# Kernel tuning notes

Hardware: AMD Instinct MI355X
Metric: run time of the kernel (lower is better)

The kernel has to match this reference:

```python
import jax, jax.numpy as jnp
from jax import lax

D_MODEL = 1024
BATCH = 8
SEQ = 4096
DEPTH = 2

GRID_W = 64
CTX_LEN = 256
N_EVEN = (DEPTH + 1) // 2
N_ODD = DEPTH // 2
RMS_EPS = 1e-6

HEAD_DIM = 64
CONV_CH = D_MODEL // 2
CONV_K = 3
ATT_Q_HEADS = (D_MODEL // 2) // HEAD_DIM
ATT_KV_HEADS = ATT_Q_HEADS // 4
ATT_GROUP = ATT_Q_HEADS // ATT_KV_HEADS
ATT_Q_DIM = ATT_Q_HEADS * HEAD_DIM
ATT_KV_DIM = ATT_KV_HEADS * HEAD_DIM
IN_SPLITS = (CONV_CH, 2 * CONV_CH, 3 * CONV_CH, 3 * CONV_CH + ATT_Q_DIM, 3 * CONV_CH + ATT_Q_DIM + ATT_KV_DIM)
IN_PROJ_DIM = 3 * CONV_CH + ATT_Q_DIM + 2 * ATT_KV_DIM
Q_BLOCK = 128
ATT_SCALE = HEAD_DIM ** -0.5
ROPE_THETA = 10000.0
ROPE_AXIS_DIM = HEAD_DIM // 2

RWKV_HEAD = 64
RWKV_HEADS = D_MODEL // RWKV_HEAD
DECAY_LORA = 64
ICLR_LORA = 64
GATE_LORA = 128
GN_EPS = 64e-5
L2_EPS = 1e-12

PEER_HEADS = 8
PEER_NKEYS = 128
PEER_EXPERTS = PEER_NKEYS * PEER_NKEYS
PEER_TOPK = 16
PEER_QDIM = 256
PEER_HALF = PEER_QDIM // 2
PEER_CHUNK = 128


def rms_norm(x, gain):
    xf = x.astype(jnp.float32)
    y = xf * lax.rsqrt(jnp.mean(xf * xf, axis=-1, keepdims=True) + RMS_EPS)
    return (y * gain.astype(jnp.float32)).astype(x.dtype)


def modulate(x, shift, scale):
    return x * (1 + scale) + shift


def rope_2d_tables(seq_len):
    t = jnp.arange(seq_len, dtype=jnp.int32)
    row = (t // GRID_W).astype(jnp.float32)
    col = (t % GRID_W).astype(jnp.float32)
    inv_freq = ROPE_THETA ** (-jnp.arange(0, ROPE_AXIS_DIM, 2, dtype=jnp.float32) / ROPE_AXIS_DIM)
    ang = jnp.concatenate([row[:, None] * inv_freq, col[:, None] * inv_freq], axis=-1)
    return jnp.cos(ang), jnp.sin(ang)


def apply_rope(x, cos, sin):
    shp = x.shape
    xf = x.astype(jnp.float32).reshape(shp[:-1] + (shp[-1] // 2, 2))
    x1, x2 = xf[..., 0], xf[..., 1]
    bshape = (cos.shape[0],) + (1,) * (x.ndim - 3) + (cos.shape[1],)
    c, s = cos.reshape(bshape), sin.reshape(bshape)
    out = jnp.stack([x1 * c - x2 * s, x1 * s + x2 * c], axis=-1)
    return out.reshape(shp).astype(x.dtype)


def short_conv(x, w):
    T = x.shape[1]
    pad = CONV_K // 2
    xp = jnp.pad(x, ((0, 0), (pad, pad), (0, 0)))
    return sum(xp[:, j:j + T] * w[j] for j in range(CONV_K))


def block_attention(q, k, v):
    B, T = q.shape[:2]
    nb = T // Q_BLOCK
    qb = jnp.moveaxis(q.reshape(B, nb, Q_BLOCK, ATT_KV_HEADS, ATT_GROUP, HEAD_DIM), 1, 0)

    def one_block(qblk):
        s = jnp.einsum('bqkgd,bskd->bkgqs', qblk, k, preferred_element_type=jnp.float32) * ATT_SCALE
        p = jax.nn.softmax(s, axis=-1).astype(v.dtype)
        return jnp.einsum('bkgqs,bskd->bqkgd', p, v)

    out = lax.map(one_block, qb)
    return jnp.moveaxis(out, 0, 1).reshape(B, T, ATT_Q_DIM)


def conv_attn_mixer(xn_c, xn_l, w_in, conv_w, q_gain, k_gain, w_out, rope_cos, rope_sin, need_ctx_out):
    B, S, _ = xn_l.shape
    L = xn_c.shape[1]
    h_l, gb_l, gc_l, q_l, k_l, v_l = jnp.split(xn_l @ w_in, IN_SPLITS, axis=-1)
    h_c, gb_c, gc_c, q_c, k_c, v_c = jnp.split(xn_c @ w_in, IN_SPLITS, axis=-1)
    k_l = apply_rope(rms_norm(k_l.reshape(B, S, ATT_KV_HEADS, HEAD_DIM), k_gain), rope_cos, rope_sin)
    k_c = rms_norm(k_c.reshape(B, L, ATT_KV_HEADS, HEAD_DIM), k_gain)
    v_l = v_l.reshape(B, S, ATT_KV_HEADS, HEAD_DIM)
    v_c = v_c.reshape(B, L, ATT_KV_HEADS, HEAD_DIM)
    q_l = apply_rope(rms_norm(q_l.reshape(B, S, ATT_Q_HEADS, HEAD_DIM), q_gain), rope_cos, rope_sin)
    att_l = block_attention(q_l.reshape(B, S, ATT_KV_HEADS, ATT_GROUP, HEAD_DIM),
                            jnp.concatenate([k_c, k_l], axis=1), jnp.concatenate([v_c, v_l], axis=1))
    conv_l = gb_l * short_conv(gc_l * h_l, conv_w)
    y_l = jnp.concatenate([conv_l, att_l], axis=-1) @ w_out
    y_c = None
    if need_ctx_out:
        q_c = rms_norm(q_c.reshape(B, L, ATT_Q_HEADS, HEAD_DIM), q_gain)
        att_c = block_attention(q_c.reshape(B, L, ATT_KV_HEADS, ATT_GROUP, HEAD_DIM), k_c, v_c)
        conv_c = gb_c * short_conv(gc_c * h_c, conv_w)
        y_c = jnp.concatenate([conv_c, att_c], axis=-1) @ w_out
    return y_l, y_c


def shift_latent(x):
    B, S, D = x.shape
    rows = S // GRID_W
    q = D // 4
    g = x.reshape(B, rows, GRID_W, D)
    left = jnp.pad(g[:, :, :-1, 0:q], ((0, 0), (0, 0), (1, 0), (0, 0)))
    right = jnp.pad(g[:, :, 1:, q:2 * q], ((0, 0), (0, 0), (0, 1), (0, 0)))
    up = jnp.pad(g[:, :-1, :, 2 * q:3 * q], ((0, 0), (1, 0), (0, 0), (0, 0)))
    down = jnp.pad(g[:, 1:, :, 3 * q:], ((0, 0), (0, 1), (0, 0), (0, 0)))
    return jnp.concatenate([left, right, up, down], axis=-1).reshape(B, S, D)


def shift_context(x):
    h = x.shape[-1] // 2
    prev = jnp.pad(x[:, :-1, :h], ((0, 0), (1, 0), (0, 0)))
    nxt = jnp.pad(x[:, 1:, h:], ((0, 0), (0, 1), (0, 0)))
    return jnp.concatenate([prev, nxt], axis=-1)


def _heads(t):
    return t.reshape(t.shape[0], t.shape[1], RWKV_HEADS, RWKV_HEAD)


def rwkv_project(xn, shifted, mu, w_r, w_k, w_v, g1, g2, k_k, k_a, w0, w1, w2, a0, a1, a2):
    f32 = jnp.float32
    xx = shifted - xn
    xr, xw, xk, xv, xa, xg = [xn + xx * mu[m] for m in range(6)]
    r = xr @ w_r
    k = xk @ w_k
    v = xv @ w_v
    g = jax.nn.sigmoid(xg @ g1) @ g2
    kk = _heads((k * k_k).astype(f32))
    kk = kk * lax.rsqrt(jnp.sum(kk * kk, axis=-1, keepdims=True) + L2_EPS)
    per_dir = []
    for d in range(2):
        logw = -jax.nn.softplus(-(w0[d] + jnp.tanh(xw @ w1[d]) @ w2[d]).astype(f32)) - 0.5
        decay = jnp.exp(-jnp.exp(logw))
        a = jax.nn.sigmoid((a0[d] + (xa @ a1[d]) @ a2[d]).astype(f32))
        kd = k.astype(f32) * (1 + (a - 1) * k_a)
        per_dir.append((_heads(decay), _heads(a), _heads(kd)))
    return _heads(r.astype(f32)), _heads(v.astype(f32)), g, kk, per_dir


def wkv_scan(r, decay, k, v, kk, a, state0, reverse, need_out):
    tm = lambda t: jnp.swapaxes(t, 0, 1)

    def step(S, inp):
        r_t, w_t, k_t, v_t, kk_t, a_t = inp
        sa = jnp.einsum('bhij,bhj->bhi', S, -kk_t)
        S = S * w_t[:, :, None, :] + sa[..., :, None] * (kk_t * a_t)[..., None, :] + v_t[..., :, None] * k_t[..., None, :]
        y = jnp.einsum('bhij,bhj->bhi', S, r_t) if need_out else None
        return S, y

    s_fin, ys = lax.scan(step, state0, (tm(r), tm(decay), tm(k), tm(v), tm(kk), tm(a)), reverse=reverse)
    return s_fin, (tm(ys) if need_out else None)


def rwkv7_bidir(xn_c, xn_l, mu, w_r, w_k, w_v, w_o, g1, g2, k_k, k_a, r_k, w0, w1, w2, a0, a1, a2, gn_w, gn_b, need_ctx_out):
    r_c, v_c, g_c, kk_c, dirs_c = rwkv_project(xn_c, shift_context(xn_c), mu, w_r, w_k, w_v, g1, g2, k_k, k_a, w0, w1, w2, a0, a1, a2)
    r_l, v_l, g_l, kk_l, dirs_l = rwkv_project(xn_l, shift_latent(xn_l), mu, w_r, w_k, w_v, g1, g2, k_k, k_a, w0, w1, w2, a0, a1, a2)
    B = xn_l.shape[0]
    state0 = jnp.zeros((B, RWKV_HEADS, RWKV_HEAD, RWKV_HEAD), jnp.float32)
    ys_l, ys_c = [], []
    for d, rev in enumerate((False, True)):
        dec_c, a_c, kd_c = dirs_c[d]
        s_ctx, y_cd = wkv_scan(r_c, dec_c, kd_c, v_c, kk_c, a_c, state0, rev, need_ctx_out)
        dec_l, a_l, kd_l = dirs_l[d]
        _, y_ld = wkv_scan(r_l, dec_l, kd_l, v_l, kk_l, a_l, s_ctx, rev, True)
        ys_l.append(y_ld)
        ys_c.append(y_cd)

    def readout(y_sum, r, v, g, k_sum):
        Bq, Tq = y_sum.shape[:2]
        mean = jnp.mean(y_sum, axis=-1, keepdims=True)
        var = jnp.mean(jnp.square(y_sum - mean), axis=-1, keepdims=True)
        yn = ((y_sum - mean) * lax.rsqrt(var + GN_EPS)).reshape(Bq, Tq, D_MODEL) * gn_w + gn_b
        bonus = (jnp.sum(r * k_sum * r_k, axis=-1, keepdims=True) * v).reshape(Bq, Tq, D_MODEL)
        return ((yn + bonus).astype(g.dtype) * g) @ w_o

    y_l = readout(ys_l[0] + ys_l[1], r_l, v_l, g_l, dirs_l[0][2] + dirs_l[1][2])
    y_c = None
    if need_ctx_out:
        y_c = readout(ys_c[0] + ys_c[1], r_c, v_c, g_c, dirs_c[0][2] + dirs_c[1][2])
    return y_l, y_c


def peer_ffn(xn, w_q, sub_keys, u_tab, v_tab):
    B, T, D = xn.shape
    chunks = xn.reshape(-1, PEER_CHUNK, D)

    def chunk_fn(xc):
        n = xc.shape[0]
        q = (xc @ w_q).reshape(n, PEER_HEADS, 2, PEER_HALF)
        s = jnp.einsum('nhpd,hpkd->nhpk', q, sub_keys, preferred_element_type=jnp.float32)
        s1, i1 = lax.top_k(s[:, :, 0], PEER_TOPK)
        s2, i2 = lax.top_k(s[:, :, 1], PEER_TOPK)
        cand_s = (s1[..., :, None] + s2[..., None, :]).reshape(n, PEER_HEADS, PEER_TOPK * PEER_TOPK)
        cand_i = (i1[..., :, None] * PEER_NKEYS + i2[..., None, :]).reshape(n, PEER_HEADS, PEER_TOPK * PEER_TOPK)
        top_s, pos = lax.top_k(cand_s, PEER_TOPK)
        idx = jnp.take_along_axis(cand_i, pos, axis=-1)
        gate = jax.nn.softmax(top_s, axis=-1)
        u = u_tab[idx]
        v = v_tab[idx]
        act = jax.nn.gelu(jnp.einsum('nd,nhkd->nhk', xc, u, preferred_element_type=jnp.float32), approximate=False)
        return jnp.einsum('nhk,nhkd->nd', (gate * act).astype(v.dtype), v)

    return lax.map(chunk_fn, chunks).reshape(B, T, D)


def setup_inputs(seed: int = 0) -> dict:
    key = jax.random.key(seed)
    ks = list(jax.random.split(key, 40))
    it = iter(ks)
    D = D_MODEL

    def nrm(shape, scale):
        return scale * jax.random.normal(next(it), shape, jnp.float32)

    inp = {}
    inp['x'] = nrm((BATCH, SEQ, D), 1.0)
    inp['c'] = nrm((BATCH, D), 1.0)
# ... rest of the reference not shown
```

## Files before the change

kernel.hip:

```cpp
#include <hip/hip_runtime.h>
#include <hip/hip_cooperative_groups.h>
#include <cstdio>
namespace cg = cooperative_groups;

#ifndef N_LAUNCH_MODE
#define N_LAUNCH_MODE 0
#endif

typedef unsigned short u16;
typedef unsigned char u8;
typedef __attribute__((ext_vector_type(8))) short bf16x8;
typedef __attribute__((ext_vector_type(16))) float f32x16;

#define NT 512
#define TTOK 34816
#define NLAT 32768
#define DM 1024
#define LDSS 72
#define LDS_BYTES 114688
#define NPHASE 22
#ifndef REPEAT_MASK
#define REPEAT_MASK 0
#endif
#ifndef PHASE_MASK
// ... 19 lines not shown
static constexpr size_t O_ROPE = O_MOD + 442368;
static constexpr size_t SZ = 68 * MiB;
static constexpr size_t O_A1R = 26 * MiB;
static constexpr size_t O_A2R = O_A1R + SZ;
static constexpr size_t O_A3R = O_A2R + SZ;
static constexpr size_t O_A4R = O_A3R + SZ;
static constexpr size_t O_A5R = O_A4R + SZ;
static constexpr size_t O_A6R = O_A5R + SZ;
static constexpr size_t O_A7R = O_A6R + SZ;
static constexpr size_t O_LORA = O_A7R;
static constexpr size_t O_BONUS = O_A7R + 26 * MiB;
static constexpr size_t WS_END = O_BONUS + 4 * MiB;
static constexpr size_t O_XN = O_A1R;
static constexpr size_t O_HGG = O_A2R;
static constexpr size_t O_Q = O_A2R + 102 * MiB;
static constexpr size_t O_KB = O_A4R;
static constexpr size_t O_VT = O_A4R + 9 * MiB;
static constexpr size_t O_PQ0 = O_A2R;
static constexpr size_t O_TAB0 = O_A5R;
static constexpr size_t O_IDX0 = O_A6R;
static constexpr size_t O_GATE0 = O_A6R + 17 * MiB;
static constexpr size_t O_HC = O_A6R + 34 * MiB;
static constexpr size_t O_COEF0 = O_A6R + 42 * MiB;
static constexpr size_t O_R = O_A2R, O_K = O_A3R, O_V = O_A4R;
static constexpr size_t O_WA0 = O_A5R, O_WA1 = O_A6R;
static constexpr size_t O_G = O_A1R;
static constexpr size_t O_Z = O_A2R;
static constexpr size_t O_TAB1 = O_A3R;
static constexpr size_t O_PQ1 = O_A5R;
static constexpr size_t O_IDX1 = O_A4R;
static constexpr size_t O_GATE1 = O_A4R + 17 * MiB;
static constexpr size_t O_COEF1 = O_A4R + 34 * MiB;

struct P {
  const float* in[35];
  float* out;
  char* ws;
  int ph_lo, ph_hi;
};

typedef __bf16 bf16x2_t __attribute__((ext_vector_type(2)));
typedef float f32x2_t __attribute__((ext_vector_type(2)));
__device__ __forceinline__ u16 f2bf(float f) {
  __bf16 b = (__bf16)f;
  return __builtin_bit_cast(u16, b);
}
__device__ __forceinline__ float bf2f(u16 h) { return __uint_as_float(((unsigned)h) << 16); }
__device__ __forceinline__ float bflo(unsigned w) { return __uint_as_float(w << 16); }
__device__ __forceinline__ float bfhi(unsigned w) { return __uint_as_float(w & 0xFFFF0000u); }
__device__ __forceinline__ unsigned pack2(float a, float b) { f32x2_t v = {a, b}; bf16x2_t r = __builtin_convertvector(v, bf16x2_t); return __builtin_bit_cast(unsigned, r); }

__device__ __forceinline__ int tid_() { int t = __builtin_amdgcn_workitem_id_x(); asm volatile("" : "+v"(t)); return t; }
template <int CTRL>
__device__ __forceinline__ float dppf(float v) {
  return __builtin_bit_cast(float, __builtin_amdgcn_update_dpp(0, __builtin_bit_cast(int, v), CTRL, 0xF, 0xF, true));
}
__device__ __forceinline__ float red8(float v) {
  v += dppf<0xB1>(v); v += dppf<0x4E>(v); v += dppf<0x141>(v); return v;
}
__device__ __forceinline__ float red16(float v) { v = red8(v); v += dppf<0x140>(v); return v; }
__device__ __forceinline__ float swapsum32(float a, float b) {
  auto r = __builtin_amdgcn_permlane32_swap(__float_as_uint(a), __float_as_uint(b), false, false);
  return __uint_as_float(r[0]) + __uint_as_float(r[1]);
}
__device__ __forceinline__ float swapsum16(float a, float b) {
  auto r = __builtin_amdgcn_permlane16_swap(__float_as_uint(a), __float_as_uint(b), false, false);
  return __uint_as_float(r[0]) + __uint_as_float(r[1]);
}
__device__ __forceinline__ float swapmax32(float a) {
  auto r = __builtin_amdgcn_permlane32_swap(__float_as_uint(a), __float_as_uint(a), false, false);
  return fmaxf(__uint_as_float(r[0]), __uint_as_float(r[1]));
}
__device__ __forceinline__ float swapmax16(float a) {
  auto r = __builtin_amdgcn_permlane16_swap(__float_as_uint(a), __float_as_uint(a), false, false);
  return fmaxf(__uint_as_float(r[0]), __uint_as_float(r[1]));
}
__device__ __forceinline__ float wave_sum(float v) {
  v = red16(v);
  v = swapsum16(v, v); v = swapsum32(v, v);
  return v;
}
__device__ __forceinline__ float sigmoidf_(float x) { return 1.f / (1.f + __expf(-x)); }

template <bool MIX, class Epi>
__device__ __forceinline__ void gemm_tile(const u16* __restrict__ A, int lda, const float* __restrict__ mu,
                                          const u16* __restrict__ B, int ldb, int K, int row0, Epi epi, u16* lds) {
  u16* sA = lds;
  u16* sB = lds + 256 * LDSS;
  const int tid = tid_(), lane = tid & 63, wave = tid >> 6;
  const int wm = wave & 3, wn = wave >> 2;
  const int r = lane & 31, h = lane >> 5;
  const int kc = tid & 7, lr = tid >> 3;
  f32x16 acc[2][2];
#pragma unroll
  for (int i = 0; i < 2; ++i)
#pragma unroll
    for (int j = 0; j < 2; ++j)
#pragma unroll
      for (int g = 0; g < 16; ++g) acc[i][j][g] = 0.f;
  uint4 pa0, pa1, pa2, pa3, ps0, ps1, ps2, ps3, pb0, pb1;
  ps0 = ps1 = ps2 = ps3 = make_uint4(0, 0, 0, 0);
  float4 m0 = make_float4(0, 0, 0, 0), m1 = m0;
  auto nbr = [&](int row, int kg) -> int {
    if (row < NLAT) {
      int t = row & 4095; int gc = t & 63, gr = t >> 6; int qd = kg >> 8;
      if (qd == 0) return gc > 0 ? row - 1 : -1;
      if (qd == 1) return gc < 63 ? row + 1 : -1;
      if (qd == 2) return gr > 0 ? row - 64 : -1;
      return gr < 63 ? row + 64 : -1;
    } else {
      int t = (row - NLAT) & 255;
      if (kg < 512) return t > 0 ? row - 1 : -1;
      return t < 255 ? row + 1 : -1;
    }
  };
  auto ldA = [&](int i, int k0, uint4& a, uint4& sx) {
    int row = row0 + lr + 64 * i;
    a = *(const uint4*)(A + (size_t)row * lda + k0 + kc * 8);
    if (MIX) {
      int nr = nbr(row, k0 + kc * 8);
      if (nr >= 0) sx = *(const uint4*)(A + (size_t)nr * lda + k0 + kc * 8);
      else sx = make_uint4(0, 0, 0, 0);
    }
  };
  auto gload = [&](int k0) {
    ldA(0, k0, pa0, ps0); ldA(1, k0, pa1, ps1); ldA(2, k0, pa2, ps2); ldA(3, k0, pa3, ps3);
    if (MIX) {
      m0 = *(const float4*)(mu + k0 + kc * 8);
      m1 = *(const float4*)(mu + k0 + kc * 8 + 4);
    }
    pb0 = *(const uint4*)(B + (size_t)lr * ldb + k0 + kc * 8);
    pb1 = *(const uint4*)(B + (size_t)(lr + 64) * ldb + k0 + kc * 8);
  };
  auto mixw = [&](unsigned x, unsigned s, float ma, float mb) -> unsigned {
    float x0 = bflo(x), x1 = bfhi(x), s0 = bflo(s), s1 = bfhi(s);
    return pack2(x0 + (s0 - x0) * ma, x1 + (s1 - x1) * mb);
  };
  auto stA = [&](int i, uint4 a, uint4 sx) {
    uint4 v = a;
    if (MIX) {
      v.x = mixw(a.x, sx.x, m0.x, m0.y);
      v.y = mixw(a.y, sx.y, m0.z, m0.w);
      v.z = mixw(a.z, sx.z, m1.x, m1.y);
      v.w = mixw(a.w, sx.w, m1.z, m1.w);
    }
    *(uint4*)(sA + (lr + 64 * i) * LDSS + kc * 8) = v;
  };
  auto lstore = [&]() {
    stA(0, pa0, ps0); stA(1, pa1, ps1); stA(2, pa2, ps2); stA(3, pa3, ps3);
    *(uint4*)(sB + lr * LDSS + kc * 8) = pb0;
    *(uint4*)(sB + (lr + 64) * LDSS + kc * 8) = pb1;
  };
  gload(0);
  for (int k0 = 0; k0 < K; k0 += 64) {
    lstore();
    __syncthreads();
    if (k0 + 64 < K) gload(k0 + 64);
#pragma unroll
    for (int kk = 0; kk < 4; ++kk) {
      bf16x8 af[2], bfr[2];
#pragma unroll
      for (int i = 0; i < 2; ++i) af[i] = *(const bf16x8*)(sA + (wm * 64 + i * 32 + r) * LDSS + kk * 16 + h * 8);
#pragma unroll
      for (int j = 0; j < 2; ++j) bfr[j] = *(const bf16x8*)(sB + (wn * 64 + j * 32 + r) * LDSS + kk * 16 + h * 8);
#pragma unroll
      for (int i = 0; i < 2; ++i)
#pragma unroll
        for (int j = 0; j < 2; ++j) acc[i][j] = __builtin_amdgcn_mfma_f32_32x32x16_bf16(af[i], bfr[j], acc[i][j], 0, 0, 0);
    }
    __syncthreads();
  }
#pragma unroll
  for (int i = 0; i < 2; ++i)
#pragma unroll
    for (int j = 0; j < 2; ++j)
#pragma unroll
      for (int g4 = 0; g4 < 4; ++g4) {
        int row = row0 + wm * 64 + i * 32 + 8 * g4 + 4 * h;
        int col = wn * 64 + j * 32 + r;
        epi(row, col, acc[i][j][g4 * 4 + 0], acc[i][j][g4 * 4 + 1], acc[i][j][g4 * 4 + 2], acc[i][j][g4 * 4 + 3]);
      }
}

__constant__ int TJOBS[18][5] = {
    {8, 0, 1024, 2304, (int)O_WIN},
    {12, 0, 1024, 1024, (int)O_WOUT},
    {14, 0, 1024, 1024, (int)O_WR},
    {15, 0, 1024, 1024, (int)O_WK},
    {16, 0, 1024, 1024, (int)O_WV},
    {17, 0, 1024, 1024, (int)O_WO},
    {18, 0, 1024, 128, (int)O_G1},
    {19, 0, 128, 1024, (int)O_G2},
    {24, 0, 1024, 64, (int)O_W1},
    {24, 65536, 1024, 64, (int)(O_W1 + 131072)},
    {27, 0, 1024, 64, (int)O_A1},
    {27, 65536, 1024, 64, (int)(O_A1 + 131072)},
    {25, 0, 64, 1024, (int)O_W2},
    {25, 65536, 64, 1024, (int)(O_W2 + 131072)},
    {28, 0, 64, 1024, (int)O_A2},
    {28, 65536, 64, 1024, (int)(O_A2 + 131072)},
    {31, 0, 1024, 2048, (int)O_WQ},
    {31, 2097152, 1024, 2048, (int)(O_WQ + 4194304)},
};

__device__ __forceinline__ void convert_bf16(const float* __restrict__ src, u16* __restrict__ dst, size_t n) {
  size_t n4 = n >> 2;
  for (size_t i = (size_t)blockIdx.x * NT + tid_(); i < n4; i += (size_t)gridDim.x * NT) {
    float4 v = ((const float4*)src)[i];
    uint2 o; o.x = pack2(v.x, v.y); o.y = pack2(v.z, v.w);
    ((uint2*)dst)[i] = o;
  }
}

__device__ __forceinline__ void convert_tab_fp8(const float* __restrict__ U, const float* __restrict__ V, char* tab);
__device__ __forceinline__ void phase_prep(const P& p, char* lds) {
  const int tid = tid_();
  float* fl = (float*)lds;
  for (int task = blockIdx.x; task < 192; task += gridDim.x) {
    int l = task / 96, cg_ = task % 96;
    float* sv = fl;
    float* red = fl + 9216;
    for (int i = tid; i < 9216; i += NT) {
      int v = i >> 10, k = i & 1023;
      float x = v < 8 ? p.in[1][v * 1024 + k] : p.in[3][k];
      sv[i] = x / (1.f + __expf(-x));
    }
    __syncthreads();
    int col = cg_ * 64 + (tid & 63), kg = tid >> 6;
    float acc[9];
#pragma unroll
    for (int v = 0; v < 9; ++v) acc[v] = 0.f;
    const float* W = p.in[4] + (size_t)l * 1024 * 6144 + col;
    for (int k = kg * 128; k < kg * 128 + 128; ++k) {
      float w = W[(size_t)k * 6144];
#pragma unroll
      for (int v = 0; v < 9; ++v) acc[v] += sv[v * 1024 + k] * w;
    }
#pragma unroll
    for (int v = 0; v < 9; ++v) red[(kg * 9 + v) * 64 + (tid & 63)] = acc[v];
    __syncthreads();
    if (tid < 576) {
      int v = tid >> 6, c = tid & 63;
      float s = p.in[5][l * 6144 + cg_ * 64 + c];
#pragma unroll
      for (int g = 0; g < 8; ++g) s += red[(g * 9 + v) * 64 + c];
      ((float*)(p.ws + O_MOD))[(l * 9 + v) * 6144 + cg_ * 64 + c] = s;
    }
    __syncthreads();
  }
  {
    int base = 0;
    for (int j = 0; j < 18; ++j) {
      int K = TJOBS[j][2], N = TJOBS[j][3];
      int tk = K >> 6, tn = N >> 6, nt = tk * tn;
      const float* src = p.in[TJOBS[j][0]] + TJOBS[j][1];
      u16* dst = (u16*)(p.ws + (size_t)(unsigned)TJOBS[j][4]);
      int first = (blockIdx.x + gridDim.x - (base % gridDim.x)) % gridDim.x;
      for (int t = first; t < nt; t += gridDim.x) {
        int k0 = (t / tn) * 64, n0 = (t % tn) * 64;
#pragma unroll
        for (int rep = 0; rep < 8; ++rep) {
          int idx = tid + NT * rep; int i = idx >> 6, jj = idx & 63;
          fl[i * 65 + jj] = src[(size_t)(k0 + i) * N + n0 + jj];
        }
// ... 650 lines not shown
          nk0 = *(const float4*)(q + 16); nk1 = *(const float4*)(q + 20); nb0 = *(const float4*)(q + 24); nb1 = *(const float4*)(q + 28);
          nd0 = *(const float4*)(q + 32); nd1 = *(const float4*)(q + 36); nvi = vq[(t + 1) * 64];
        }
        float sa = (S[0] * k0.x + S[1] * k0.y) + (S[2] * k0.z + S[3] * k0.w) + ((S[4] * k1.x + S[5] * k1.y) + (S[6] * k1.z + S[7] * k1.w));
        sa = red8(sa);
        S[0] = fmaf(S[0], w0.x, fmaf(-sa, b0.x, vi * d0.x));
        S[1] = fmaf(S[1], w0.y, fmaf(-sa, b0.y, vi * d0.y));
        S[2] = fmaf(S[2], w0.z, fmaf(-sa, b0.z, vi * d0.z));
        S[3] = fmaf(S[3], w0.w, fmaf(-sa, b0.w, vi * d0.w));
        S[4] = fmaf(S[4], w1.x, fmaf(-sa, b1.x, vi * d1.x));
        S[5] = fmaf(S[5], w1.y, fmaf(-sa, b1.y, vi * d1.y));
        S[6] = fmaf(S[6], w1.z, fmaf(-sa, b1.z, vi * d1.z));
        S[7] = fmaf(S[7], w1.w, fmaf(-sa, b1.w, vi * d1.w));
        float y = (S[0] * r0.x + S[1] * r0.y) + (S[2] * r0.z + S[3] * r0.w) + ((S[4] * r1.x + S[5] * r1.y) + (S[6] * r1.z + S[7] * r1.w));
        y = red8(y);
        if (c == 0) ybuf[t * 64 + irow] = f2bf(y);
      }
      __syncthreads();
      if (ch >= 8 && !dummy) {
        int row = rowof(ch * 32 + ps);
        uint2 yv = *(const uint2*)(ybuf + ps * 64 + col4);
        *(uint2*)(WA + (size_t)row * 2048 + hh * 128 + col4 * 2) = yv;
      }
      if (ch + 1 < 136) prep(cur ^ 1);
      __syncthreads();
    }
  }
}

__device__ __forceinline__ void phase_readout(const P& p) {
  const u16* Vp = (const u16*)(p.ws + O_V);
  const u16* G = (const u16*)(p.ws + O_G);
  u16* Z = (u16*)(p.ws + O_Z);
  const float* BON = (const float*)(p.ws + O_BONUS);
  const size_t gt = (size_t)blockIdx.x * NT + tid_(), gn = (size_t)gridDim.x * NT;
  for (size_t it = gt; it < (size_t)NLAT * 16 * 8; it += gn) {
    int sub = (int)(it & 7); size_t grp = it >> 3;
    int hh = (int)(grp & 15); int row = (int)(grp >> 4);
    uint4 y0 = *(const uint4*)(p.ws + O_WA0 + (size_t)row * 2048 + hh * 128 + sub * 16);
    uint4 y1 = *(const uint4*)(p.ws + O_WA1 + (size_t)row * 2048 + hh * 128 + sub * 16);
    float y[8] = {bflo(y0.x) + bflo(y1.x), bfhi(y0.x) + bfhi(y1.x), bflo(y0.y) + bflo(y1.y), bfhi(y0.y) + bfhi(y1.y),
                  bflo(y0.z) + bflo(y1.z), bfhi(y0.z) + bfhi(y1.z), bflo(y0.w) + bflo(y1.w), bfhi(y0.w) + bfhi(y1.w)};
    float s = 0.f;
#pragma unroll
    for (int e = 0; e < 8; ++e) s += y[e];
    float mean = red8(s) * (1.f / 64.f);
    float vs = 0.f;
#pragma unroll
    for (int e = 0; e < 8; ++e) { y[e] -= mean; vs += y[e] * y[e]; }
    float var = red8(vs) * (1.f / 64.f);
    float rs = rsqrtf(var + 64e-5f);
    float bonus = BON[(size_t)row * 16 + hh] + BON[(size_t)NLAT * 16 + (size_t)row * 16 + hh];
    int col = hh * 64 + sub * 8;
    uint4 vv = *(const uint4*)(Vp + (size_t)row * DM + col);
    uint4 gg = *(const uint4*)(G + (size_t)row * DM + col);
    float vf[8] = {bflo(vv.x), bfhi(vv.x), bflo(vv.y), bfhi(vv.y), bflo(vv.z), bfhi(vv.z), bflo(vv.w), bfhi(vv.w)};
    float gf[8] = {bflo(gg.x), bfhi(gg.x), bflo(gg.y), bfhi(gg.y), bflo(gg.z), bfhi(gg.z), bflo(gg.w), bfhi(gg.w)};
    float z[8];
#pragma unroll
    for (int e = 0; e < 8; ++e) z[e] = (y[e] * rs * p.in[29][col + e] + p.in[30][col + e] + bonus * vf[e]) * gf[e];
    uint4 ov; ov.x = pack2(z[0], z[1]); ov.y = pack2(z[2], z[3]); ov.z = pack2(z[4], z[5]); ov.w = pack2(z[6], z[7]);
    *(uint4*)(Z + (size_t)row * DM + col) = ov;
  }
}

__global__ void __launch_bounds__(NT) fwd_kernel(P p) {
  extern __shared__ __attribute__((aligned(16))) char lds[];
  cg::grid_group grid = cg::this_grid();
  char* ws = p.ws;
  const float* mod0 = (const float*)(ws + O_MOD);
  const float* mod1 = mod0 + 9 * 6144;
  for (int ph = p.ph_lo; ph < p.ph_hi; ++ph) {
    if (ph > p.ph_lo) grid.sync();
    if (!((PHASE_MASK >> ph) & 1)) continue;
    const int nrep = ((REPEAT_MASK >> ph) & 1) ? 2 : 1;
    for (int rep = 0; rep < nrep; ++rep) {
    const bool dummy = rep + 1 < nrep;
    if (rep) grid.sync();
    switch (ph) {
      case 0: phase_prep(p, lds); break;
      case 1: phase_norm(p, p.in[0], p.in[2], p.in[6], 0, 0, TTOK, (u16*)(ws + O_XN)); break;
      case 2: {
        u16* hgg = (u16*)(ws + O_HGG); u16* Q = (u16*)(ws + O_Q); u16* KBp = (u16*)(ws + O_KB); u16* VT = (u16*)(ws + O_VT);
        for (int t = blockIdx.x; t < 136 * 18; t += gridDim.x) {
          int mt = t / 18, nt = t % 18;
          int n0 = nt * 128;
          auto epi = [&](int row, int col, float v0, float v1, float v2, float v3) {
            int n = n0 + col;
            float v[4] = {v0, v1, v2, v3};
            if (n < 1536) {
#pragma unroll
              for (int j = 0; j < 4; ++j) hgg[(size_t)(row + j) * 1536 + n] = f2bf(v[j]);
            } else if (n < 2048) {
#pragma unroll
              for (int j = 0; j < 4; ++j) Q[(size_t)(row + j) * 512 + n - 1536] = f2bf(v[j]);
            } else if (n < 2176) {
#pragma unroll
              for (int j = 0; j < 4; ++j) KBp[(size_t)(row + j) * 128 + n - 2048] = f2bf(v[j]);
            } else {
              int kvh = (n - 2176) >> 6, d = (n - 2176) & 63;
              int b, pos;
              if (row < NLAT) { b = row >> 12; pos = 256 + (row & 4095); } else { b = (row - NLAT) >> 8; pos = (row - NLAT) & 255; }
              uint2 o; o.x = pack2(v0, v1); o.y = pack2(v2, v3);
              *(uint2*)(VT + ((size_t)((b * 2 + kvh) * 64 + d)) * 4352 + pos) = o;
            }
          };
          gemm_tile<false>((const u16*)(ws + O_XN), 1024, nullptr, (const u16*)(ws + O_WIN) + (size_t)n0 * 1024, 1024, 1024,
                           mt * 256, epi, (u16*)lds);
        }
      } break;
      case 3: phase_conv_qk(p); break;
      case 4: phase_attn(p, lds); break;
      case 5: {
        float* HC = (float*)(ws + O_HC);
        for (int t = blockIdx.x; t < 136 * 8; t += gridDim.x) {
          int mt = t / 8, nt = t % 8;
          int n0 = nt * 128;
          auto epi = [&](int row, int col, float v0, float v1, float v2, float v3) {
            int n = n0 + col;
            float v[4] = {v0, v1, v2, v3};
#pragma unroll
            for (int j = 0; j < 4; ++j) {
              int rw = row + j;
              if (rw < NLAT) {
                float g = mod0[(rw >> 12) * 6144 + 2048 + n];
                p.out[(size_t)rw * DM + n] = p.in[0][(size_t)rw * DM + n] + g * v[j];
              } else {
                float g = mod0[8 * 6144 + 2048 + n];
                HC[(size_t)(rw - NLAT) * DM + n] = p.in[2][(size_t)(rw - NLAT) * DM + n] + g * v[j];
              }
            }
          };
          gemm_tile<false>((const u16*)(ws + O_XN), 1024, nullptr, (const u16*)(ws + O_WOUT) + (size_t)n0 * 1024, 1024, 1024,
                           mt * 256, epi, (u16*)lds);
        }
      } break;
      case 6: phase_norm(p, p.out, (const float*)(ws + O_HC), p.in[7], 0, 3, TTOK, (u16*)(ws + O_XN)); break;
      case 7: case 18: {
        int layer = ph == 7 ? 0 : 1;
        int mtiles = layer == 0 ? 136 : 128;
        u16* PQ = (u16*)(ws + (layer == 0 ? O_PQ0 : O_PQ1));
        const u16* Wq = (const u16*)(ws + O_WQ) + (size_t)layer * 2048 * 1024;
        for (int t = blockIdx.x; t < mtiles * 16; t += gridDim.x) {
          int mt = t / 16, nt = t % 16;
          int n0 = nt * 128;
          auto epi = [&](int row, int col, float v0, float v1, float v2, float v3) {
            int n = n0 + col;
            float v[4] = {v0, v1, v2, v3};
#pragma unroll
            for (int j = 0; j < 4; ++j) PQ[(size_t)(row + j) * 2048 + n] = f2bf(v[j]);
          };
          gemm_tile<false>((const u16*)(ws + O_XN), 1024, nullptr, Wq + (size_t)n0 * 1024, 1024, 1024, mt * 256, epi, (u16*)lds);
        }
      } break;
      case 8: phase_peer_topk(p, 0, (const u16*)(ws + O_PQ0), TTOK, (int*)(ws + O_IDX0), (float*)(ws + O_GATE0), lds); break;
      case 9: phase_peer_act(p, (const u16*)(ws + O_XN), ws + O_TAB0, (const int*)(ws + O_IDX0), (const float*)(ws + O_GATE0),
                             (float*)(ws + O_COEF0), TTOK, lds); break;
      case 10: phase_peer_sum(p, 0, ws + O_TAB0, (const int*)(ws + O_IDX0), (const float*)(ws + O_COEF0), TTOK, dummy ? (float*)(ws + O_A2R) : nullptr); break;
      case 11: phase_norm(p, p.out, (const float*)(ws + O_HC), p.in[6] + 1024, 1, 0, TTOK, (u16*)(ws + O_XN)); break;
      case 12: {
        u16* LORA = (u16*)(ws + O_LORA);
        for (int t = blockIdx.x; t < 136 * 27; t += gridDim.x) {
          int mt = t / 27, nt = t % 27;
          const u16* Bp; int mixi; u16* dstp = nullptr; int kind;
          if (nt < 8) { Bp = (const u16*)(ws + O_WR) + (size_t)nt * 128 * 1024; mixi = 0; dstp = (u16*)(ws + O_R) + nt * 128; kind = 0; }
          else if (nt < 16) { Bp = (const u16*)(ws + O_WK) + (size_t)(nt - 8) * 128 * 1024; mixi = 2; dstp = (u16*)(ws + O_K) + (nt - 8) * 128; kind = 0; }
          else if (nt < 24) { Bp = (const u16*)(ws + O_WV) + (size_t)(nt - 16) * 128 * 1024; mixi = 3; dstp = (u16*)(ws + O_V) + (nt - 16) * 128; kind = 0; }
          else if (nt == 24) { Bp = (const u16*)(ws + O_W1); mixi = 1; kind = 1; }
          else if (nt == 25) { Bp = (const u16*)(ws + O_A1); mixi = 4; kind = 2; }
          else { Bp = (const u16*)(ws + O_G1); mixi = 5; kind = 3; }
          auto epi = [&](int row, int col, float v0, float v1, float v2, float v3) {
            float v[4] = {v0, v1, v2, v3};
            if (kind == 0) {
#pragma unroll
              for (int j = 0; j < 4; ++j) dstp[(size_t)(row + j) * 1024 + col] = f2bf(v[j]);
            } else if (kind == 1) {
#pragma unroll
              for (int j = 0; j < 4; ++j) LORA[(size_t)(row + j) * 384 + col] = f2bf(tanhf(v[j]));
            } else if (kind == 2) {
#pragma unroll
              for (int j = 0; j < 4; ++j) LORA[(size_t)(row + j) * 384 + 128 + col] = f2bf(v[j]);
            } else {
#pragma unroll
              for (int j = 0; j < 4; ++j) LORA[(size_t)(row + j) * 384 + 256 + col] = f2bf(sigmoidf_(v[j]));
            }
          };
          gemm_tile<true>((const u16*)(ws + O_XN), 1024, p.in[13] + mixi * 1024, Bp, 1024, 1024, mt * 256, epi, (u16*)lds);
        }
      } break;
      case 13: {
        const u16* LORA = (const u16*)(ws + O_LORA);
        u16* G = (u16*)(ws + O_G);
        for (int t = blockIdx.x; t < 136 * 40; t += gridDim.x) {
          int mt = t / 40, nt = t % 40;
          int grp = nt >> 3, n0 = (nt & 7) * 128;
          const u16* Ap; const u16* Bp; int K, ldb;
          if (grp < 2) { Ap = LORA + grp * 64; Bp = (const u16*)(ws + O_W2) + (size_t)grp * 65536 + (size_t)n0 * 64; K = 64; ldb = 64; }
          else if (grp < 4) { Ap = LORA + 128 + (grp - 2) * 64; Bp = (const u16*)(ws + O_A2) + (size_t)(grp - 2) * 65536 + (size_t)n0 * 64; K = 64; ldb = 64; }
          else { Ap = LORA + 256; Bp = (const u16*)(ws + O_G2) + (size_t)n0 * 128; K = 128; ldb = 128; }
          int d = grp & 1;
          u8* WA = (u8*)(ws + (d ? O_WA1 : O_WA0));
          auto epi = [&](int row, int col, float v0, float v1, float v2, float v3) {
            int n = n0 + col;
            float v[4] = {v0, v1, v2, v3};
            if (grp < 2) {
              float w0 = p.in[23][d * 1024 + n];
#pragma unroll
              for (int j = 0; j < 4; ++j) {
                float x = w0 + v[j];
                float dec = __expf(-0.6065306597126334f * sigmoidf_(x));
                float q = rintf((dec - 0.5f) * 510.f);
                q = fminf(fmaxf(q, 0.f), 255.f);
                WA[(size_t)(row + j) * 2048 + (n >> 6) * 128 + (n & 63)] = (u8)q;
              }
            } else if (grp < 4) {
              float a0 = p.in[26][d * 1024 + n];
#pragma unroll
              for (int j = 0; j < 4; ++j) {
                float a = sigmoidf_(a0 + v[j]);
                float q = fminf(fmaxf(rintf(a * 255.f), 0.f), 255.f);
                WA[(size_t)(row + j) * 2048 + (n >> 6) * 128 + 64 + (n & 63)] = (u8)q;
              }
            } else {
#pragma unroll
              for (int j = 0; j < 4; ++j) G[(size_t)(row + j) * 1024 + n] = f2bf(v[j]);
            }
          };
          gemm_tile<false>(Ap, 384, nullptr, Bp, ldb, K, mt * 256, epi, (u16*)lds);
        }
      } break;
      case 14: phase_scan(p, lds, dummy); break;
      case 15:
        phase_readout(p);
        convert_tab_fp8(p.in[33] + (size_t)16384 * 1024, p.in[34] + (size_t)16384 * 1024, ws + O_TAB1);
        break;
      case 16: {
        for (int t = blockIdx.x; t < 128 * 8; t += gridDim.x) {
          int mt = t / 8, nt = t % 8;
          int n0 = nt * 128;
          auto epi = [&](int row, int col, float v0, float v1, float v2, float v3) {
            int n = n0 + col;
            float v[4] = {v0, v1, v2, v3};
#pragma unroll
            for (int j = 0; j < 4; ++j) {
              int rw = row + j;
              float g = mod1[(rw >> 12) * 6144 + 2048 + n];
              p.out[(size_t)rw * DM + n] += g * v[j];
            }
          };
          gemm_tile<false>((const u16*)(ws + O_Z), 1024, nullptr, (const u16*)(ws + O_WO) + (size_t)n0 * 1024, 1024, 1024,
                           mt * 256, epi, (u16*)lds);
        }
      } break;
      case 17: phase_norm(p, p.out, nullptr, p.in[7] + 1024, 1, 3, NLAT, (u16*)(ws + O_XN)); break;
      case 19: phase_peer_topk(p, 1, (const u16*)(ws + O_PQ1), NLAT, (int*)(ws + O_IDX1), (float*)(ws + O_GATE1), lds); break;
      case 20: phase_peer_act(p, (const u16*)(ws + O_XN), ws + O_TAB1, (const int*)(ws + O_IDX1), (const float*)(ws + O_GATE1),
                              (float*)(ws + O_COEF1), NLAT, lds); break;
      case 21: phase_peer_sum(p, 1, ws + O_TAB1, (const int*)(ws + O_IDX1), (const float*)(ws + O_COEF1), NLAT, dummy ? (float*)(ws + O_A5R) : nullptr); break;
      default: break;
    }
    }
  }
}

extern "C" void kernel_launch(void* const* d_in, const int* in_sizes, int n_in, void* d_out, int out_size, void* d_ws,
                              size_t ws_size, hipStream_t stream) {
  static int grid = 0;
  if (grid == 0) {
    if (n_in != 35 || ws_size < WS_END) {
      fprintf(stderr, "kernel_launch: unexpected n_in %d or ws_size %zu (need %zu)\n", n_in, ws_size, (size_t)WS_END);
      grid = -1;
      return;
    }
    int dev = 0, cus = 0, per_cu = 0;
    hipGetDevice(&dev);
    hipDeviceGetAttribute(&cus, hipDeviceAttributeMultiprocessorCount, dev);
    hipFuncSetAttribute((const void*)fwd_kernel, hipFuncAttributeMaxDynamicSharedMemorySize, LDS_BYTES);
    hipOccupancyMaxActiveBlocksPerMultiprocessor(&per_cu, (const void*)fwd_kernel, NT, LDS_BYTES);
    (void)hipGetLastError();
    if (per_cu < 1) per_cu = 1;
    grid = (cus / 8) * 8;
    if (grid > cus * per_cu) grid = cus * per_cu;
  }
  if (grid < 0) return;
  P p{};
  for (int i = 0; i < 35; ++i) p.in[i] = (const float*)d_in[i];
  p.out = (float*)d_out;
  p.ws = (char*)d_ws;
#if N_LAUNCH_MODE == 0
  p.ph_lo = 0; p.ph_hi = NPHASE;
  void* args[] = {&p};
  hipError_t e = hipLaunchCooperativeKernel((const void*)fwd_kernel, dim3(grid), dim3(NT), args, LDS_BYTES, stream);
  if (e != hipSuccess) fprintf(stderr, "cooperative launch failed: %s (grid %d)\n", hipGetErrorString(e), grid);
#else
  for (int ph = 0; ph < NPHASE; ++ph) {
    p.ph_lo = ph; p.ph_hi = ph + 1;
    hipLaunchKernelGGL(fwd_kernel, dim3(grid), dim3(NT), LDS_BYTES, stream, p);
  }
#endif
}
```

Measured before the change: 7.287 ms.

## Stage GEMM epilogues through LDS for coalesced stores and add 256-wide tiles

```diff
diff --git a/kernel.hip b/kernel.hip
--- a/kernel.hip
+++ b/kernel.hip
@@ -125,9 +125,9 @@
 }
 __device__ __forceinline__ float sigmoidf_(float x) { return 1.f / (1.f + __expf(-x)); }
 
-template <bool MIX, class Epi>
+template <bool MIX, int OM, class Epi, class Dst>
 __device__ __forceinline__ void gemm_tile(const u16* __restrict__ A, int lda, const float* __restrict__ mu,
-                                          const u16* __restrict__ B, int ldb, int K, int row0, Epi epi, u16* lds) {
+                                          const u16* __restrict__ B, int ldb, int K, int row0, Epi epi, Dst dstf, u16* lds) {
   u16* sA = lds;
   u16* sB = lds + 256 * LDSS;
   const int tid = tid_(), lane = tid & 63, wave = tid >> 6;
@@ -209,20 +209,188 @@
 #pragma unroll
       for (int i = 0; i < 2; ++i)
 #pragma unroll
-        for (int j = 0; j < 2; ++j) acc[i][j] = __builtin_amdgcn_mfma_f32_32x32x16_bf16(af[i], bfr[j], acc[i][j], 0, 0, 0);
-    }
-    __syncthreads();
-  }
-#pragma unroll
-  for (int i = 0; i < 2; ++i)
+        for (int j = 0; j < 2; ++j) {
+          if (OM == 0) acc[i][j] = __builtin_amdgcn_mfma_f32_32x32x16_bf16(af[i], bfr[j], acc[i][j], 0, 0, 0);
+          else acc[i][j] = __builtin_amdgcn_mfma_f32_32x32x16_bf16(bfr[j], af[i], acc[i][j], 0, 0, 0);
+        }
+    }
+    __syncthreads();
+  }
+  if constexpr (OM == 0) {
+#pragma unroll
+    for (int i = 0; i < 2; ++i)
+#pragma unroll
+      for (int j = 0; j < 2; ++j)
+#pragma unroll
+        for (int g4 = 0; g4 < 4; ++g4) {
+          int row = row0 + wm * 64 + i * 32 + 8 * g4 + 4 * h;
+          int col = wn * 64 + j * 32 + r;
+          epi(row, col, acc[i][j][g4 * 4 + 0], acc[i][j][g4 * 4 + 1], acc[i][j][g4 * 4 + 2], acc[i][j][g4 * 4 + 3]);
+        }
+  } else if constexpr (OM == 1) {
+    u16* st = lds;
+#pragma unroll
+    for (int i = 0; i < 2; ++i)
+#pragma unroll
+      for (int j = 0; j < 2; ++j)
+#pragma unroll
+        for (int g4 = 0; g4 < 4; ++g4) {
+          const int rl = wm * 64 + i * 32 + r, c0 = wn * 64 + j * 32 + 8 * g4 + 4 * h;
+          uint2 o;
+          o.x = pack2(epi(acc[i][j][g4 * 4 + 0], row0 + rl, c0 + 0), epi(acc[i][j][g4 * 4 + 1], row0 + rl, c0 + 1));
+          o.y = pack2(epi(acc[i][j][g4 * 4 + 2], row0 + rl, c0 + 2), epi(acc[i][j][g4 * 4 + 3], row0 + rl, c0 + 3));
+          *(uint2*)(st + rl * 136 + c0) = o;
+        }
+    __syncthreads();
+#pragma unroll
+    for (int q = 0; q < 8; ++q) {
+      const int id = tid + NT * q, rl = id >> 4, c8 = id & 15;
+      const uint4 v = *(const uint4*)(st + rl * 136 + c8 * 8);
+      *(uint4*)(dstf(row0 + rl) + c8 * 8) = v;
+    }
+    __syncthreads();
+  } else {
+    u8* st = (u8*)lds;
+#pragma unroll
+    for (int i = 0; i < 2; ++i)
+#pragma unroll
+      for (int j = 0; j < 2; ++j)
+#pragma unroll
+        for (int g4 = 0; g4 < 4; ++g4) {
+          const int rl = wm * 64 + i * 32 + r, c0 = wn * 64 + j * 32 + 8 * g4 + 4 * h;
+          unsigned o = epi(acc[i][j][g4 * 4 + 0], row0 + rl, c0 + 0) | (epi(acc[i][j][g4 * 4 + 1], row0 + rl, c0 + 1) << 8) |
+                       (epi(acc[i][j][g4 * 4 + 2], row0 + rl, c0 + 2) << 16) | (epi(acc[i][j][g4 * 4 + 3], row0 + rl, c0 + 3) << 24);
+          *(unsigned*)(st + rl * 144 + c0) = o;
+        }
+    __syncthreads();
+#pragma unroll
+    for (int q = 0; q < 4; ++q) {
+      const int id = tid + NT * q, rl = id >> 3, c16 = id & 7;
+      const uint4 v = *(const uint4*)(st + rl * 144 + c16 * 16);
+      *(uint4*)(dstf(row0 + rl, c16)) = v;
+    }
+    __syncthreads();
+  }
+}
+
+template <bool MIX, class Epi, class Dst>
+__device__ __forceinline__ void gemm_tile256(const u16* __restrict__ A, int lda, const float* __restrict__ mu,
+                                             const u16* __restrict__ B, int ldb, int K, int row0, Epi epi, Dst dstf, u16* lds) {
+  u16* sA = lds;
+  u16* sB = lds + 256 * LDSS;
+  const int tid = tid_(), lane = tid & 63, wave = tid >> 6;
+  const int wm = wave & 1, wn = wave >> 1;
+  const int r = lane & 31, h = lane >> 5;
+  const int kc = tid & 7, lr = tid >> 3;
+  f32x16 acc[4][2];
+#pragma unroll
+  for (int i = 0; i < 4; ++i)
 #pragma unroll
     for (int j = 0; j < 2; ++j)
 #pragma unroll
-      for (int g4 = 0; g4 < 4; ++g4) {
-        int row = row0 + wm * 64 + i * 32 + 8 * g4 + 4 * h;
-        int col = wn * 64 + j * 32 + r;
-        epi(row, col, acc[i][j][g4 * 4 + 0], acc[i][j][g4 * 4 + 1], acc[i][j][g4 * 4 + 2], acc[i][j][g4 * 4 + 3]);
-      }
+      for (int g = 0; g < 16; ++g) acc[i][j][g] = 0.f;
+  uint4 pa0, pa1, pa2, pa3, ps0, ps1, ps2, ps3, pb0, pb1, pb2, pb3;
+  ps0 = ps1 = ps2 = ps3 = make_uint4(0, 0, 0, 0);
+  float4 m0 = make_float4(0, 0, 0, 0), m1 = m0;
+  auto nbr = [&](int row, int kg) -> int {
+    if (row < NLAT) {
+      int t = row & 4095; int gc = t & 63, gr = t >> 6; int qd = kg >> 8;
+      if (qd == 0) return gc > 0 ? row - 1 : -1;
+      if (qd == 1) return gc < 63 ? row + 1 : -1;
+      if (qd == 2) return gr > 0 ? row - 64 : -1;
+      return gr < 63 ? row + 64 : -1;
+    } else {
+      int t = (row - NLAT) & 255;
+      if (kg < 512) return t > 0 ? row - 1 : -1;
+      return t < 255 ? row + 1 : -1;
+    }
+  };
+  auto ldA = [&](int i, int k0, uint4& a, uint4& sx) {
+    int row = row0 + lr + 64 * i;
+    a = *(const uint4*)(A + (size_t)row * lda + k0 + kc * 8);
+    if (MIX) {
+      int nr = nbr(row, k0 + kc * 8);
+      if (nr >= 0) sx = *(const uint4*)(A + (size_t)nr * lda + k0 + kc * 8);
+      else sx = make_uint4(0, 0, 0, 0);
+    }
+  };
+  auto gload = [&](int k0) {
+    ldA(0, k0, pa0, ps0); ldA(1, k0, pa1, ps1); ldA(2, k0, pa2, ps2); ldA(3, k0, pa3, ps3);
+    if (MIX) {
+      m0 = *(const float4*)(mu + k0 + kc * 8);
+      m1 = *(const float4*)(mu + k0 + kc * 8 + 4);
+    }
+    pb0 = *(const uint4*)(B + (size_t)lr * ldb + k0 + kc * 8);
+    pb1 = *(const uint4*)(B + (size_t)(lr + 64) * ldb + k0 + kc * 8);
+    pb2 = *(const uint4*)(B + (size_t)(lr + 128) * ldb + k0 + kc * 8);
+    pb3 = *(const uint4*)(B + (size_t)(lr + 192) * ldb + k0 + kc * 8);
+  };
+  auto mixw = [&](unsigned x, unsigned s_, float ma, float mb) -> unsigned {
+    float x0 = bflo(x), x1 = bfhi(x), s0 = bflo(s_), s1 = bfhi(s_);
+    return pack2(x0 + (s0 - x0) * ma, x1 + (s1 - x1) * mb);
+  };
+  auto stA = [&](int i, uint4 a, uint4 sx) {
+    uint4 v = a;
+    if (MIX) {
+      v.x = mixw(a.x, sx.x, m0.x, m0.y);
+      v.y = mixw(a.y, sx.y, m0.z, m0.w);
+      v.z = mixw(a.z, sx.z, m1.x, m1.y);
+      v.w = mixw(a.w, sx.w, m1.z, m1.w);
+    }
+    *(uint4*)(sA + (lr + 64 * i) * LDSS + kc * 8) = v;
+  };
+  auto lstore = [&]() {
+    stA(0, pa0, ps0); stA(1, pa1, ps1); stA(2, pa2, ps2); stA(3, pa3, ps3);
+    *(uint4*)(sB + lr * LDSS + kc * 8) = pb0;
+    *(uint4*)(sB + (lr + 64) * LDSS + kc * 8) = pb1;
+    *(uint4*)(sB + (lr + 128) * LDSS + kc * 8) = pb2;
+    *(uint4*)(sB + (lr + 192) * LDSS + kc * 8) = pb3;
+  };
+  gload(0);
+  for (int k0 = 0; k0 < K; k0 += 64) {
+    lstore();
+    __syncthreads();
+    if (k0 + 64 < K) gload(k0 + 64);
+#pragma unroll
+    for (int kk = 0; kk < 4; ++kk) {
+      bf16x8 af[4], bfr[2];
+#pragma unroll
+      for (int i = 0; i < 4; ++i) af[i] = *(const bf16x8*)(sA + (wm * 128 + i * 32 + r) * LDSS + kk * 16 + h * 8);
+#pragma unroll
+      for (int j = 0; j < 2; ++j) bfr[j] = *(const bf16x8*)(sB + (wn * 64 + j * 32 + r) * LDSS + kk * 16 + h * 8);
+#pragma unroll
+      for (int i = 0; i < 4; ++i)
+#pragma unroll
+        for (int j = 0; j < 2; ++j) acc[i][j] = __builtin_amdgcn_mfma_f32_32x32x16_bf16(bfr[j], af[i], acc[i][j], 0, 0, 0);
+    }
+    __syncthreads();
+  }
+  u16* st = lds;
+#pragma unroll
+  for (int half = 0; half < 2; ++half) {
+    if ((wn >> 1) == half) {
+#pragma unroll
+      for (int i = 0; i < 4; ++i)
+#pragma unroll
+        for (int j = 0; j < 2; ++j)
+#pragma unroll
+          for (int g4 = 0; g4 < 4; ++g4) {
+            const int rl = wm * 128 + i * 32 + r, cl = (wn & 1) * 64 + j * 32 + 8 * g4 + 4 * h, c0 = half * 128 + cl;
+            uint2 o;
+            o.x = pack2(epi(acc[i][j][g4 * 4 + 0], row0 + rl, c0 + 0), epi(acc[i][j][g4 * 4 + 1], row0 + rl, c0 + 1));
+            o.y = pack2(epi(acc[i][j][g4 * 4 + 2], row0 + rl, c0 + 2), epi(acc[i][j][g4 * 4 + 3], row0 + rl, c0 + 3));
+            *(uint2*)(st + rl * 136 + cl) = o;
+          }
+    }
+    __syncthreads();
+#pragma unroll
+    for (int q = 0; q < 8; ++q) {
+      const int id = tid + NT * q, rl = id >> 4, c8 = id & 15;
+      const uint4 v = *(const uint4*)(st + rl * 136 + c8 * 8);
+      *(uint4*)(dstf(row0 + rl) + half * 128 + c8 * 8) = v;
+    }
+    __syncthreads();
+  }
 }
 
 __constant__ int TJOBS[18][5] = {
@@ -1039,8 +1207,19 @@
       case 1: phase_norm(p, p.in[0], p.in[2], p.in[6], 0, 0, TTOK, (u16*)(ws + O_XN)); break;
       case 2: {
         u16* hgg = (u16*)(ws + O_HGG); u16* Q = (u16*)(ws + O_Q); u16* KBp = (u16*)(ws + O_KB); u16* VT = (u16*)(ws + O_VT);
-        for (int t = blockIdx.x; t < 136 * 18; t += gridDim.x) {
-          int mt = t / 18, nt = t % 18;
+        for (int t = blockIdx.x; t < 136 * 10; t += gridDim.x) {
+          int mt = t / 10, ntw = t % 10;
+          if (ntw < 8) {
+            const int n0w = ntw * 256;
+            u16* dbase; int dld;
+            if (n0w < 1536) { dbase = hgg + n0w; dld = 1536; } else { dbase = Q + (n0w - 1536); dld = 512; }
+            auto xf = [&](float v, int row, int col) -> float { return v; };
+            auto dstf = [&](int row) -> u16* { return dbase + (size_t)row * dld; };
+            gemm_tile256<false>((const u16*)(ws + O_XN), 1024, nullptr, (const u16*)(ws + O_WIN) + (size_t)n0w * 1024, 1024, 1024,
+                                mt * 256, xf, dstf, (u16*)lds);
+            continue;
+          }
+          int nt = 8 + ntw;
           int n0 = nt * 128;
           auto epi = [&](int row, int col, float v0, float v1, float v2, float v3) {
             int n = n0 + col;
@@ -1062,8 +1241,17 @@
               *(uint2*)(VT + ((size_t)((b * 2 + kvh) * 64 + d)) * 4352 + pos) = o;
             }
           };
-          gemm_tile<false>((const u16*)(ws + O_XN), 1024, nullptr, (const u16*)(ws + O_WIN) + (size_t)n0 * 1024, 1024, 1024,
-                           mt * 256, epi, (u16*)lds);
+          if (nt < 17) {
+            u16* dbase; int dld;
+            if (n0 < 1536) { dbase = hgg + n0; dld = 1536; } else if (n0 < 2048) { dbase = Q + (n0 - 1536); dld = 512; } else { dbase = KBp + (n0 - 2048); dld = 128; }
+            auto xf = [&](float v, int row, int col) -> float { return v; };
+            auto dstf = [&](int row) -> u16* { return dbase + (size_t)row * dld; };
+            gemm_tile<false, 1>((const u16*)(ws + O_XN), 1024, nullptr, (const u16*)(ws + O_WIN) + (size_t)n0 * 1024, 1024, 1024,
+                                mt * 256, xf, dstf, (u16*)lds);
+          } else {
+            gemm_tile<false, 0>((const u16*)(ws + O_XN), 1024, nullptr, (const u16*)(ws + O_WIN) + (size_t)n0 * 1024, 1024, 1024,
+                                mt * 256, epi, 0, (u16*)lds);
+          }
         }
       } break;
       case 3: phase_conv_qk(p); break;
@@ -1088,8 +1276,8 @@
               }
             }
           };
-          gemm_tile<false>((const u16*)(ws + O_XN), 1024, nullptr, (const u16*)(ws + O_WOUT) + (size_t)n0 * 1024, 1024, 1024,
-                           mt * 256, epi, (u16*)lds);
+          gemm_tile<false, 0>((const u16*)(ws + O_XN), 1024, nullptr, (const u16*)(ws + O_WOUT) + (size_t)n0 * 1024, 1024, 1024,
+                              mt * 256, epi, 0, (u16*)lds);
         }
       } break;
       case 6: phase_norm(p, p.out, (const float*)(ws + O_HC), p.in[7], 0, 3, TTOK, (u16*)(ws + O_XN)); break;
@@ -1098,16 +1286,18 @@
         int mtiles = layer == 0 ? 136 : 128;
         u16* PQ = (u16*)(ws + (layer == 0 ? O_PQ0 : O_PQ1));
         const u16* Wq = (const u16*)(ws + O_WQ) + (size_t)layer * 2048 * 1024;
-        for (int t = blockIdx.x; t < mtiles * 16; t += gridDim.x) {
-          int mt = t / 16, nt = t % 16;
-          int n0 = nt * 128;
+        for (int t = blockIdx.x; t < mtiles * 8; t += gridDim.x) {
+          int mt = t / 8, nt = t % 8;
+          int n0 = nt * 256;
           auto epi = [&](int row, int col, float v0, float v1, float v2, float v3) {
             int n = n0 + col;
             float v[4] = {v0, v1, v2, v3};
 #pragma unroll
             for (int j = 0; j < 4; ++j) PQ[(size_t)(row + j) * 2048 + n] = f2bf(v[j]);
           };
-          gemm_tile<false>((const u16*)(ws + O_XN), 1024, nullptr, Wq + (size_t)n0 * 1024, 1024, 1024, mt * 256, epi, (u16*)lds);
+          auto xf = [&](float v, int row, int col) -> float { return v; };
+          auto dstf = [&](int row) -> u16* { return PQ + (size_t)row * 2048 + n0; };
+          gemm_tile256<false>((const u16*)(ws + O_XN), 1024, nullptr, Wq + (size_t)n0 * 1024, 1024, 1024, mt * 256, xf, dstf, (u16*)lds);
         }
       } break;
       case 8: phase_peer_topk(p, 0, (const u16*)(ws + O_PQ0), TTOK, (int*)(ws + O_IDX0), (float*)(ws + O_GATE0), lds); break;
@@ -1142,7 +1332,11 @@
               for (int j = 0; j < 4; ++j) LORA[(size_t)(row + j) * 384 + 256 + col] = f2bf(sigmoidf_(v[j]));
             }
           };
-          gemm_tile<true>((const u16*)(ws + O_XN), 1024, p.in[13] + mixi * 1024, Bp, 1024, 1024, mt * 256, epi, (u16*)lds);
+          auto xf = [&](float v, int row, int col) -> float { return kind == 1 ? tanhf(v) : (kind == 3 ? sigmoidf_(v) : v); };
+          u16* dbase = kind == 0 ? dstp : (LORA + (kind - 1) * 128);
+          const int dld = kind == 0 ? 1024 : 384;
+          auto dstf = [&](int row) -> u16* { return dbase + (size_t)row * dld; };
+          gemm_tile<true, 1>((const u16*)(ws + O_XN), 1024, p.in[13] + mixi * 1024, Bp, 1024, 1024, mt * 256, xf, dstf, (u16*)lds);
         }
       } break;
       case 13: {
@@ -1183,7 +1377,25 @@
               for (int j = 0; j < 4; ++j) G[(size_t)(row + j) * 1024 + n] = f2bf(v[j]);
             }
           };
-          gemm_tile<false>(Ap, 384, nullptr, Bp, ldb, K, mt * 256, epi, (u16*)lds);
+          if (grp < 4) {
+            const float* b0p = (grp < 2 ? p.in[23] : p.in[26]) + d * 1024 + n0;
+            auto q8 = [&](float v, int row, int col) -> unsigned {
+              float x = b0p[col] + v;
+              float qv;
+              if (grp < 2) { float dec = __expf(-0.6065306597126334f * sigmoidf_(x)); qv = rintf((dec - 0.5f) * 510.f); }
+              else { qv = rintf(sigmoidf_(x) * 255.f); }
+              return (unsigned)fminf(fmaxf(qv, 0.f), 255.f);
+            };
+            auto dst8 = [&](int row, int c16) -> u8* {
+              int n = n0 + c16 * 16;
+              return WA + (size_t)row * 2048 + (n >> 6) * 128 + (grp < 2 ? 0 : 64) + (n & 63);
+            };
+            gemm_tile<false, 2>(Ap, 384, nullptr, Bp, ldb, K, mt * 256, q8, dst8, (u16*)lds);
+          } else {
+            auto xf = [&](float v, int row, int col) -> float { return v; };
+            auto dstf = [&](int row) -> u16* { return G + (size_t)row * 1024 + n0; };
+            gemm_tile<false, 1>(Ap, 384, nullptr, Bp, ldb, K, mt * 256, xf, dstf, (u16*)lds);
+          }
         }
       } break;
       case 14: phase_scan(p, lds, dummy); break;
@@ -1205,8 +1417,8 @@
               p.out[(size_t)rw * DM + n] += g * v[j];
             }
           };
-          gemm_tile<false>((const u16*)(ws + O_Z), 1024, nullptr, (const u16*)(ws + O_WO) + (size_t)n0 * 1024, 1024, 1024,
-                           mt * 256, epi, (u16*)lds);
+          gemm_tile<false, 0>((const u16*)(ws + O_Z), 1024, nullptr, (const u16*)(ws + O_WO) + (size_t)n0 * 1024, 1024, 1024,
+                              mt * 256, epi, 0, (u16*)lds);
         }
       } break;
       case 17: phase_norm(p, p.out, nullptr, p.in[7] + 1024, 1, 3, NLAT, (u16*)(ws + O_XN)); break;
```

Result: no change. 7.266 ms (-0.3%).
